# Optimization experiments

Measured on AMD Instinct MI355X. Metric: run time of the kernel, lower is better.

The kernel has to match this reference:

```python
import math
import jax, jax.numpy as jnp
from jax import lax

D_MODEL = 1024
BATCH = 8
SEQ = 2048
DEPTH = 4
DEC_BATCH = 128
DEC_SEQ = 8
PAST_LEN = 16384

SSD_HEAD_DIM = 64
SSD_HEADS = D_MODEL // SSD_HEAD_DIM
SSD_INNER = SSD_HEADS * SSD_HEAD_DIM
SSD_GROUPS = 2
SSD_STATE = 128
SSD_CONV = 4
SSD_CHUNK = 128
SSD_CONV_DIM = SSD_INNER + 2 * SSD_GROUPS * SSD_STATE
DT_MIN = 0.001
DT_MAX = 0.1
SGU_WIDTH = D_MODEL // 2
SGU_GROUPS = 4
SGU_CHUNK = 128
SGU_GW = SGU_WIDTH // SGU_GROUPS
POOL_WIDTH = D_MODEL // 2
POOL_WINDOWS = (2, 4, 8, 16)
POOL_GROUPS = len(POOL_WINDOWS)
POOL_GW = POOL_WIDTH // POOL_GROUPS
POOL_BUF = max(POOL_WINDOWS) - 1
D_FF = -(-8 * D_MODEL // (3 * 256)) * 256
PLE_DIM = 256
N_BRANCH = 3
EPS = 1e-6
O_Z = 0
O_XBC = O_Z + SSD_INNER
O_DT = O_XBC + SSD_CONV_DIM
O_UV = O_DT + SSD_HEADS
O_POOL = O_UV + 2 * SGU_WIDTH
O_GATE = O_POOL + POOL_WIDTH
IN_DIM = O_GATE + N_BRANCH * D_MODEL


def rmsnorm(x, g):
    xf = x.astype(jnp.float32)
    y = xf * lax.rsqrt(jnp.mean(xf * xf, axis=-1, keepdims=True) + EPS)
    return (y * g.astype(jnp.float32)).astype(x.dtype)


def segsum(a):
    cs = jnp.cumsum(a, axis=-1)
    diff = cs[..., :, None] - cs[..., None, :]
    T = a.shape[-1]
    mask = jnp.tril(jnp.ones((T, T), dtype=bool))
    return jnp.where(mask, diff, -jnp.inf)


def ssd_scan(xdt, da, b, c, h0):
    n, L, H, P = xdt.shape
    G, N = b.shape[2], b.shape[3]
    R = H // G
    Q = min(SSD_CHUNK, L)
    Lp = -(-L // Q) * Q
    pad = Lp - L
    if pad:
        pw = ((0, 0), (0, pad), (0, 0), (0, 0))
        xdt = jnp.pad(xdt, pw)
        b = jnp.pad(b, pw)
        c = jnp.pad(c, pw)
        da = jnp.pad(da, ((0, 0), (0, pad), (0, 0)))
    nc = Lp // Q
    X = xdt.reshape(n, nc, Q, G, R, P)
    A = da.reshape(n, nc, Q, G, R).transpose(0, 3, 4, 1, 2)
    Bc = b.reshape(n, nc, Q, G, N)
    Cc = c.reshape(n, nc, Q, G, N)
    A_cs = jnp.cumsum(A, axis=-1)
    Lmat = jnp.exp(segsum(A))
    CB = jnp.einsum('bclgn,bcsgn->bgcls', Cc, Bc)
    y_diag = jnp.einsum('bgrcls,bcsgrp->bclgrp', CB[:, :, None] * Lmat, X)
    decay_states = jnp.exp(A_cs[..., -1:] - A_cs)
    states = jnp.einsum('bclgn,bgrcl,bclgrp->bcgrpn', Bc, decay_states, X)
    states = jnp.concatenate([h0.reshape(n, 1, G, R, P, N), states], axis=1)
    chunk_tot = jnp.pad(A_cs[..., -1], ((0, 0), (0, 0), (0, 0), (1, 0)))
    decay_chunk = jnp.exp(segsum(chunk_tot))
    new_states = jnp.einsum('bgrzc,bcgrpn->bzgrpn', decay_chunk, states)
    prev_states, final = new_states[:, :-1], new_states[:, -1]
    y_off = jnp.einsum('bclgn,bcgrpn,bgrcl->bclgrp', Cc, prev_states, jnp.exp(A_cs))
    y = (y_diag + y_off).reshape(n, Lp, H, P)[:, :L]
    return y, final.reshape(n, H, P, N)


def ssd_branch(z, xbc, dt_raw, conv_buf, h0, conv_w, conv_b, dt_bias, a_log, d_skip, norm_g):
    n, L, _ = xbc.shape
    dtype = xbc.dtype
    f32 = jnp.float32
    xp = jnp.concatenate([conv_buf.astype(dtype), xbc], axis=1)
    new_conv = xp[:, -(SSD_CONV - 1):]
    acc = xp[:, 0:L] * conv_w[0]
    for k in range(1, SSD_CONV):
        acc = acc + xp[:, k:k + L] * conv_w[k]
    xbc_c = jax.nn.silu((acc + conv_b).astype(f32))
    xs = xbc_c[..., :SSD_INNER].reshape(n, L, SSD_HEADS, SSD_HEAD_DIM)
    bs = xbc_c[..., SSD_INNER:SSD_INNER + SSD_GROUPS * SSD_STATE].reshape(n, L, SSD_GROUPS, SSD_STATE)
    cs = xbc_c[..., SSD_INNER + SSD_GROUPS * SSD_STATE:].reshape(n, L, SSD_GROUPS, SSD_STATE)
    dt = jax.nn.softplus(dt_raw.astype(f32) + dt_bias.astype(f32))
    a = -jnp.exp(a_log.astype(f32))
    y, h_last = ssd_scan(xs * dt[..., None], dt * a, bs, cs, h0.astype(f32))
    y = y + d_skip.astype(f32)[:, None] * xs
    y = y.reshape(n, L, SSD_INNER) * jax.nn.silu(z.astype(f32))
    yg = y.reshape(n, L, SSD_GROUPS, SSD_INNER // SSD_GROUPS)
    yg = yg * lax.rsqrt(jnp.mean(yg * yg, axis=-1, keepdims=True) + EPS)
    y = yg.reshape(n, L, SSD_INNER) * norm_g.astype(f32)
    return y.astype(dtype), new_conv, h_last.astype(h0.dtype)


def sgu_branch(uv, ln_g, ln_b, w_sp, b_sp):
    n, L, _ = uv.shape
    dtype = uv.dtype
    f32 = jnp.float32
    a = jax.nn.gelu(uv.astype(f32))
    u, v = a[..., :SGU_WIDTH], a[..., SGU_WIDTH:]
    mu = jnp.mean(v, axis=-1, keepdims=True)
    var = jnp.mean(jnp.square(v - mu), axis=-1, keepdims=True)
    vn = (v - mu) * lax.rsqrt(var + EPS) * ln_g.astype(f32) + ln_b.astype(f32)
    Lp = -(-L // SGU_CHUNK) * SGU_CHUNK
    vp = jnp.pad(vn, ((0, 0), (0, Lp - L), (0, 0)))
    vc = vp.reshape(n, Lp // SGU_CHUNK, SGU_CHUNK, SGU_GROUPS, SGU_GW)
    wm = w_sp.astype(f32) * jnp.tril(jnp.ones((SGU_CHUNK, SGU_CHUNK), f32))
    s = jnp.einsum('gts,bcsgd->bctgd', wm, vc) + b_sp.astype(f32).T[None, None, :, :, None]
    s = s.reshape(n, Lp, SGU_WIDTH)[:, :L]
    return (u * s).astype(dtype), vn.astype(dtype)


def pool_branch(xc, buf, start, pool_w, pool_scale):
    n, L, C = xc.shape
    f32 = jnp.float32
    xf = xc.astype(f32)
    xp = jnp.concatenate([buf.astype(f32), xf], axis=1)
    new_buf = xp[:, -POOL_BUF:].astype(xc.dtype)
    cs = jnp.concatenate([jnp.zeros((n, 1, C), f32), jnp.cumsum(xp, axis=1)], axis=1)
    pos = start + jnp.arange(L)
    means = []
    for g, w in enumerate(POOL_WINDOWS):
        sl = slice(g * POOL_GW, (g + 1) * POOL_GW)
        hi = cs[:, POOL_BUF + 1:POOL_BUF + 1 + L, sl]
        lo = cs[:, POOL_BUF + 1 - w:POOL_BUF + 1 - w + L, sl]
        cnt = jnp.minimum(pos + 1, w).astype(f32)
        means.append((hi - lo) / cnt[None, :, None])
    pooled = jnp.concatenate(means, axis=-1)
    d = (pooled - xf).reshape(n, L, POOL_GROUPS, POOL_GW)
    y = jnp.einsum('blgc,gcd->blgd', d, pool_w.astype(f32)).reshape(n, L, C) * pool_scale.astype(f32)
    return y.astype(xc.dtype), new_buf


def trunk(x, p, conv_state, ssm_state, pool_state, start, W):
    (norm_mix, w_in, conv_w, conv_b, dt_bias, a_log, d_skip, ssd_norm, sgu_ln_g, sgu_ln_b,
     w_spatial, b_spatial, pool_w, pool_scale, w_br_a, w_br_b, w_br_c, w_out, norm_ffn,
     w_gate_up, w_down, norm_ple, w_ple_gate, w_ple_up, final_norm) = W
    n, L, _ = x.shape
    v_from = ((start + L - 1) // SGU_CHUNK) * SGU_CHUNK - start
    convs, ssms, pools, vrows = [], [], [], []
    for i in range(DEPTH):
        h = rmsnorm(x, norm_mix[i])
        proj = h @ w_in[i]
        ya, c_new, s_new = ssd_branch(proj[..., O_Z:O_XBC], proj[..., O_XBC:O_DT], proj[..., O_DT:O_UV],
                                      conv_state[i], ssm_state[i], conv_w[i], conv_b[i], dt_bias[i],
                                      a_log[i], d_skip[i], ssd_norm[i])
        yb, v_new = sgu_branch(proj[..., O_UV:O_POOL], sgu_ln_g[i], sgu_ln_b[i], w_spatial[i], b_spatial[i])
        yc, p_new = pool_branch(proj[..., O_POOL:O_GATE], pool_state[i], start, pool_w[i], pool_scale[i])
        g = jax.nn.sigmoid(proj[..., O_GATE:].astype(jnp.float32)).astype(x.dtype)
        merged = (g[..., :D_MODEL] * (ya @ w_br_a[i])
                  + g[..., D_MODEL:2 * D_MODEL] * (yb @ w_br_b[i])
                  + g[..., 2 * D_MODEL:] * (yc @ w_br_c[i]))
        x = x + merged @ w_out[i]
        h = rmsnorm(x, norm_ffn[i])
        gu = h @ w_gate_up[i]
        x = x + (jax.nn.silu(gu[..., :D_FF]) * gu[..., D_FF:]) @ w_down[i]
        h = rmsnorm(x, norm_ple[i])
        x = x + (p[i] @ w_ple_up[i]) * jax.nn.sigmoid(h @ w_ple_gate[i])
        convs.append(c_new)
        ssms.append(s_new)
        pools.append(p_new)
        vrows.append(v_new[:, v_from:])
    y = rmsnorm(x, final_norm)
    return y, jnp.stack(convs), jnp.stack(ssms), jnp.stack(pools), jnp.stack(vrows)


def setup_inputs(seed: int = 0) -> dict:
    key = jax.random.key(seed)
    keys = list(jax.random.split(key, 32))
    f32 = jnp.float32

    def nrm(k, shape, scale):
        return jax.random.normal(k, shape, f32) * scale

    x_prompt = nrm(keys[0], (BATCH, SEQ, D_MODEL), 1.0)
    x_sample = nrm(keys[1], (DEC_BATCH, DEC_SEQ, D_MODEL), 1.0)
    state_conv = nrm(keys[2], (DEPTH, DEC_BATCH, SSD_CONV - 1, SSD_CONV_DIM), 1.0)
    state_ssm = nrm(keys[3], (DEPTH, DEC_BATCH, SSD_HEADS, SSD_HEAD_DIM, SSD_STATE), 0.3)
    state_pool = nrm(keys[4], (DEPTH, DEC_BATCH, POOL_BUF, POOL_WIDTH), 1.0)
    p_prompt = nrm(keys[5], (DEPTH, BATCH, SEQ, PLE_DIM), 1.0)
    p_sample = nrm(keys[6], (DEPTH, DEC_BATCH, DEC_SEQ, PLE_DIM), 1.0)
    norm_mix = 1.0 + nrm(keys[7], (DEPTH, D_MODEL), 0.02)
    w_in = nrm(keys[8], (DEPTH, D_MODEL, IN_DIM), D_MODEL ** -0.5)
    conv_w = nrm(keys[9], (DEPTH, SSD_CONV, SSD_CONV_DIM), SSD_CONV ** -0.5)
    conv_b = nrm(keys[10], (DEPTH, SSD_CONV_DIM), 0.02)
    dt0 = jnp.exp(jax.random.uniform(keys[11], (DEPTH, SSD_HEADS), f32, math.log(DT_MIN), math.log(DT_MAX)))
    dt_bias = dt0 + jnp.log(-jnp.expm1(-dt0))
    a_log = jnp.log(jax.random.uniform(keys[12], (DEPTH, SSD_HEADS), f32, 1.0, 16.0))
    d_skip = 1.0 + nrm(keys[13], (DEPTH, SSD_HEADS), 0.02)
    ssd_norm = 1.0 + nrm(keys[14], (DEPTH, SSD_INNER), 0.02)
    sgu_ln_g = 1.0 + nrm(keys[15], (DEPTH, SGU_WIDTH), 0.02)
    sgu_ln_b = nrm(keys[16], (DEPTH, SGU_WIDTH), 0.02)
    w_spatial = nrm(keys[17], (DEPTH, SGU_GROUPS, SGU_CHUNK, SGU_CHUNK), SGU_CHUNK ** -0.5)
# ... rest of the reference not shown
```

## Files before the change

### kernel.hip

```cpp
#include <hip/hip_runtime.h>
#include <hip/hip_cooperative_groups.h>
#include <cstdio>
namespace cg = cooperative_groups;

#define LAS __attribute__((address_space(3)))
typedef unsigned short bf16_t;
typedef unsigned char uchar;
typedef short bf16x8 __attribute__((ext_vector_type(8)));
typedef float f32x4 __attribute__((ext_vector_type(4)));
typedef unsigned u32x4 __attribute__((ext_vector_type(4)));
typedef unsigned u32x2 __attribute__((ext_vector_type(2)));

#ifndef MULTI_LAUNCH
#define MULTI_LAUNCH 0
#endif

constexpr int MT = 17408, MPR = 16384, DM = 1024, NPROJ = 7168, NIN = 7424, DFF = 2816;
constexpr float EPS = 1e-6f;
constexpr int NTHR = 512;
constexpr int LDS_BYTES = 141312;
constexpr int C_Z = 0, C_XBC = 1024, C_U = 2560, C_V = 3072, C_POOL = 3584, C_GA = 4096, C_GB = 5120, C_GC = 6144;
constexpr size_t al256(size_t x) { return (x + 255) & ~(size_t)255; }
constexpr size_t WS_WIN = 0;
constexpr size_t WS_WBR = WS_WIN + (size_t)4 * NIN * 1024 * 2;
constexpr size_t WS_WOUT = WS_WBR + (size_t)4 * 1024 * 2048 * 2;
constexpr size_t WS_WGU = WS_WOUT + (size_t)4 * 1024 * 1024 * 2;
constexpr size_t WS_WDN = WS_WGU + (size_t)4 * 5632 * 1024 * 2;
constexpr size_t WS_WPG = WS_WDN + (size_t)4 * 1024 * 2816 * 2;
constexpr size_t WS_WPU = WS_WPG + (size_t)4 * 1024 * 1024 * 2;
constexpr size_t WS_X = WS_WPU + (size_t)4 * 1024 * 256 * 2;
constexpr size_t WS_XN = WS_X + (size_t)MT * 1024 * 4;
constexpr size_t WS_RSS = WS_XN + (size_t)MT * 1024 * 2;
constexpr size_t WS_PROJ = al256(WS_RSS + (size_t)13 * MT * 16 * 4);
constexpr size_t WS_DT = WS_PROJ + (size_t)MT * NPROJ * 2;
constexpr size_t WS_Y = WS_DT + (size_t)MT * 16 * 4;
constexpr size_t WS_SSQ = WS_Y + (size_t)MT * 2048 * 2;
constexpr size_t WS_MRG = WS_SSQ + (size_t)MT * 16 * 4;
constexpr size_t WS_ACT = WS_MRG + (size_t)MT * 1024 * 2;
constexpr size_t WS_UP = WS_ACT + (size_t)MT * DFF * 2;
constexpr size_t WS_PBF = WS_UP + (size_t)4 * MT * 1024 * 2;
constexpr size_t WS_XN2 = WS_PBF + (size_t)4 * MT * 256 * 2;
constexpr size_t WS_BAR = WS_XN2 + (size_t)MT * 1024 * 2;
constexpr size_t WS_END = WS_BAR + 16384;
constexpr size_t O_Y = 0;
constexpr size_t O_CONVP = (size_t)MT * 1024;
constexpr size_t O_SSMP = O_CONVP + (size_t)4 * 8 * 3 * 1536;
constexpr size_t O_POOLP = O_SSMP + (size_t)4 * 8 * 16 * 64 * 128;
constexpr size_t O_VP = O_POOLP + (size_t)4 * 8 * 15 * 512;
constexpr size_t O_CONVS = O_VP + (size_t)4 * 8 * 128 * 512;
constexpr size_t O_SSMS = O_CONVS + (size_t)4 * 128 * 3 * 1536;
constexpr size_t O_POOLS = O_SSMS + (size_t)4 * 128 * 16 * 64 * 128;
constexpr size_t O_VS = O_POOLS + (size_t)4 * 128 * 15 * 512;
constexpr size_t O_END = O_VS + (size_t)4 * 128 * 8 * 512;

struct Params {
    const float* in[32];
    float* out;
    uchar* ws;
    int ph_lo, ph_hi;
};
enum { I_XP = 0, I_XS, I_SCONV, I_SSSM, I_SPOOL, I_PP, I_PS, I_NMIX, I_WIN, I_CONVW, I_CONVB, I_DTB, I_ALOG, I_DSKIP, I_SSDN, I_LNG, I_LNB, I_WSP, I_BSP,
       I_POOLW, I_POOLS, I_WBRA, I_WBRB, I_WBRC, I_WOUT, I_NFFN, I_WGU, I_WDN, I_NPLE, I_WPG, I_WPU, I_FN };


__device__ __forceinline__ int launder_s(int i) { asm volatile("" : "+s"(i)); return i; }
__device__ __forceinline__ int launder_v(int i) { asm volatile("" : "+v"(i)); return i; }
template <class T> __device__ __forceinline__ T* launder_p(T* p) { asm volatile("" : "+s"(p)); return p; }
__device__ __forceinline__ size_t launder_z() { size_t z = 0; asm volatile("" : "+s"(z)); return z; }
typedef const float __attribute__((address_space(1)))* gcf_t;
#define PIN(i) ((const float*)(gcf_t)(P.in[launder_s(i)]))
#define TIDX launder_v((int)threadIdx.x)
#define BIDX launder_s((int)blockIdx.x)
#define GDIM launder_s((int)gridDim.x)
__device__ __forceinline__ unsigned cvt_pk_bf16(float lo, float hi) { unsigned r; asm("v_cvt_pk_bf16_f32 %0, %1, %2" : "=v"(r) : "v"(lo), "v"(hi)); return r; }
__device__ __forceinline__ float bf_lo(unsigned w) { return __uint_as_float(w << 16); }
__device__ __forceinline__ float bf_hi(unsigned w) { return __uint_as_float(w & 0xffff0000u); }
__device__ __forceinline__ float bf1(bf16_t b) { return __uint_as_float(((unsigned)b) << 16); }
__device__ __forceinline__ float frcp(float x) { return __builtin_amdgcn_rcpf(x); }
__device__ __forceinline__ float sigmoidf_(float x) { return frcp(1.0f + __expf(-x)); }
__device__ __forceinline__ float siluf_(float x) { return x * sigmoidf_(x); }
__device__ __forceinline__ float gelu_tanh(float x) { const float u = 1.5957691216057308f * (x + 0.044715f * x * x * x); return x * sigmoidf_(u); }
__device__ __forceinline__ float softplusf_(float x) { return x > 20.f ? x : log1pf(__expf(x)); }
__device__ __forceinline__ float shx(float v, int m) { return __shfl_xor(v, m, 64); }

__device__ __forceinline__ float rownorm(const float* rssp, int row) {
    const f32x4 a = *(const f32x4*)(rssp + (size_t)row * 16), b = *(const f32x4*)(rssp + (size_t)row * 16 + 4), c = *(const f32x4*)(rssp + (size_t)row * 16 + 8), d = *(const f32x4*)(rssp + (size_t)row * 16 + 12);
    const float s = ((a[0] + a[1]) + (a[2] + a[3])) + ((b[0] + b[1]) + (b[2] + b[3])) + ((c[0] + c[1]) + (c[2] + c[3])) + ((d[0] + d[1]) + (d[2] + d[3]));
    return rsqrtf(s * (1.0f / 1024.0f) + EPS);
}
constexpr int BM = 256, BK = 64, HALF = 128, HTB = HALF * BK * 2, NXCD = 8, WGM = 8;
__device__ __forceinline__ int lds_byte(int r, int c) { const int st = (r >> 4) * 2 + (c >> 5), rr = r & 15, cc = c & 31, ob = rr * 64 + cc * 2; return st * 1024 + (ob ^ (((ob >> 9) & 1) << 5)); }
__device__ __forceinline__ void stage_rc(int b, int& R, int& C) { const int st = b / 1024, sb = b % 1024, swz = sb ^ (((sb >> 9) & 1) << 5); R = (st >> 1) * 16 + swz / 64; C = (st & 1) * 32 + (swz % 64) / 2; }

struct Unit { int pm, pn, seg, lay; };
enum { EPI_UP = 0, EPI_P1, EPI_P3, EPI_P4, EPI_P5, EPI_P6, EPI_P7 };

struct GPh {
    const bf16_t* A; const bf16_t* Bt; int lda, ldb, K, nM, nN, nseg, nlay; size_t a_lay, b_lay;
    int G, c;
    const float* rss; float* rss_next; const float* gnext; float* X; bf16_t* XN; bf16_t* O; float* DT; const bf16_t* PROJ; const float* SSQ; const bf16_t* UPB;
    __device__ __forceinline__ bool next(int i, Unit& u) const {
        const int tiles = nM * nN; const long L = (long)(i / nseg) * G + c; if (L >= (long)tiles * nlay) return false;
        u.seg = i % nseg; u.lay = (int)(L / tiles); int wgid = (int)(L % tiles);
        { const int q = tiles / NXCD, r = tiles % NXCD, xcd = wgid % NXCD, off = wgid / NXCD; wgid = (xcd < r ? xcd * (q + 1) : r * (q + 1) + (xcd - r) * q) + off; }
        const int nig = WGM * nN, gid = wgid / nig, fm = gid * WGM, gsz = (nM - fm) < WGM ? (nM - fm) : WGM;
        u.pm = fm + ((wgid % nig) % gsz); u.pn = (wgid % nig) / gsz; return true;
    }
    __device__ __forceinline__ const char* pa(const Unit& u) const { return (const char*)(A + u.lay * a_lay + (size_t)u.pm * BM * lda + (size_t)u.seg * K); }
    __device__ __forceinline__ const char* pb(const Unit& u) const { return (const char*)(Bt + u.lay * b_lay + (size_t)u.pn * BM * ldb + (size_t)u.seg * K); }
};

__device__ __forceinline__ void p3_rowscale(const GPh& P, const int row, const int seg, float& rs0, float& rs1) {
    rs0 = 1.f; rs1 = 1.f;
    if (seg < 2) { const f32x4 a0 = *(const f32x4*)(P.SSQ + (size_t)row * 16), a1 = *(const f32x4*)(P.SSQ + (size_t)row * 16 + 4), b0 = *(const f32x4*)(P.SSQ + (size_t)row * 16 + 8), b1 = *(const f32x4*)(P.SSQ + (size_t)row * 16 + 12);
        rs0 = rsqrtf((a0[0] + a0[1] + a0[2] + a0[3] + a1[0] + a1[1] + a1[2] + a1[3]) * (1.0f / 512.0f) + EPS);
// ... 307 lines not shown
        const int lane = tid & 63, wv = tid >> 6;
        float* X = (float*)(ws + WS_X); bf16_t* XN = (bf16_t*)(ws + WS_XN); float* RSS = (float*)(ws + WS_RSS);
        const float* g0 = PIN(I_NMIX);
        for (int row = bid * 8 + wv; row < MT; row += G * 8) {
            const float* src = row < MPR ? PIN(I_XP) + (size_t)row * 1024 : PIN(I_XS) + (size_t)(row - MPR) * 1024;
            float ss = 0.f;
#pragma unroll
            for (int i = 0; i < 4; ++i) { const int col = i * 256 + lane * 4; const f32x4 v = *(const f32x4*)(src + col); const f32x4 gg = *(const f32x4*)(g0 + col);
                *(f32x4*)(X + (size_t)row * 1024 + col) = v; ss += v[0] * v[0] + v[1] * v[1] + v[2] * v[2] + v[3] * v[3];
                u32x2 o; o.x = cvt_pk_bf16(v[0] * gg[0], v[1] * gg[1]); o.y = cvt_pk_bf16(v[2] * gg[2], v[3] * gg[3]); *(u32x2*)(XN + (size_t)row * 1024 + col) = o; }
#pragma unroll
            for (int s = 1; s < 64; s <<= 1) ss += shx(ss, s);
            if (lane < 16) RSS[(size_t)row * 16 + lane] = lane == 0 ? ss : 0.f;
        }
    }
    {
        bf16_t* PBF = (bf16_t*)(ws + WS_PBF);
        const size_t n4 = (size_t)4 * MT * 256 / 4;
        for (size_t i = (size_t)bid * NTHR + tid; i < n4; i += (size_t)G * NTHR) {
            const size_t e = i * 4; const int l = (int)(e / ((size_t)MT * 256)); const size_t rem = e % ((size_t)MT * 256); const int row = (int)(rem >> 8), col = (int)(rem & 255);
            const float* src = row < MPR ? PIN(I_PP) + ((size_t)l * MPR + row) * 256 + col : PIN(I_PS) + ((size_t)l * 1024 + (row - MPR)) * 256 + col;
            const f32x4 v = *(const f32x4*)src; u32x2 o; o.x = cvt_pk_bf16(v[0], v[1]); o.y = cvt_pk_bf16(v[2], v[3]); *(u32x2*)(PBF + e) = o;
        }
    }
}

constexpr int L_CS = 0, L_BS = 34816, L_BDT = 69632, L_XT = 104448, L_SB = 121856, L_SC = 139264;
__device__ __forceinline__ int xbc_chan(int cc, int h, int g) { return cc < 64 ? h * 64 + cc : (cc < 192 ? 1024 + g * 128 + (cc - 64) : 1280 + g * 128 + (cc - 192)); }

__device__ __forceinline__ void ssd_prompt(LAS uchar* lds, const Params& P, int l, int b, int h) {
    const int tid = TIDX, lane = tid & 63, w = tid >> 6, fr = lane & 15, fq = lane >> 4, g = h >> 3;
    const bf16_t* PROJ = (const bf16_t*)((P.ws + launder_z()) + WS_PROJ); const float* DT = (const float*)((P.ws + launder_z()) + WS_DT);
    bf16_t* Y = (bf16_t*)((P.ws + launder_z()) + WS_Y); float* SSQ = (float*)((P.ws + launder_z()) + WS_SSQ);
    LAS float* acs = (LAS float*)(lds + L_SC); LAS float* dtv = acs + 128; LAS float* eacs = acs + 256; LAS float* decdt = acs + 384;
    const float a_h = -__expf(PIN(I_ALOG)[l * 16 + h]), dtb = PIN(I_DTB)[l * 16 + h], Dh = PIN(I_DSKIP)[l * 16 + h];
    f32x4 S[4];
#pragma unroll
    for (int i = 0; i < 4; ++i) S[i] = (f32x4){0.f, 0.f, 0.f, 0.f};
    const int cg = tid % 40, rsg = tid / 40; const int ch = xbc_chan(cg * 8, h, g);
    for (int c = 0; c < 16; ++c) {
        const int grow0 = b * 2048 + c * 128;
        __syncthreads();
        if (w == 0) {
            const float r0 = DT[(size_t)(grow0 + 2 * lane) * 16 + h], r1 = DT[(size_t)(grow0 + 2 * lane + 1) * 16 + h];
            const float d0 = softplusf_(r0 + dtb), d1 = softplusf_(r1 + dtb); const float a0 = d0 * a_h, a1 = d1 * a_h;
            float inc = a0 + a1;
#pragma unroll
            for (int s = 1; s < 64; s <<= 1) { const float o = __shfl_up(inc, s, 64); if (lane >= s) inc += o; }
            const float tot = __shfl(inc, 63, 64); const float c1 = inc, c0 = inc - a1;
            acs[2 * lane] = c0; acs[2 * lane + 1] = c1; dtv[2 * lane] = d0; dtv[2 * lane + 1] = d1;
            eacs[2 * lane] = __expf(c0); eacs[2 * lane + 1] = __expf(c1); decdt[2 * lane] = __expf(tot - c0) * d0; decdt[2 * lane + 1] = __expf(tot - c1) * d1;
        }
        __syncthreads();
        if (tid < 320) {
    float cw[4][8], cbv[8];
#pragma unroll
        for (int k = 0; k < 4; ++k) { const f32x4 a = *(const f32x4*)(PIN(I_CONVW) + (size_t)(l * 4 + k) * 1536 + ch), cc = *(const f32x4*)(PIN(I_CONVW) + (size_t)(l * 4 + k) * 1536 + ch + 4);
            cw[k][0] = a[0]; cw[k][1] = a[1]; cw[k][2] = a[2]; cw[k][3] = a[3]; cw[k][4] = cc[0]; cw[k][5] = cc[1]; cw[k][6] = cc[2]; cw[k][7] = cc[3]; }
        const f32x4 a = *(const f32x4*)(PIN(I_CONVB) + (size_t)l * 1536 + ch), cc = *(const f32x4*)(PIN(I_CONVB) + (size_t)l * 1536 + ch + 4);
        cbv[0] = a[0]; cbv[1] = a[1]; cbv[2] = a[2]; cbv[3] = a[3]; cbv[4] = cc[0]; cbv[5] = cc[1]; cbv[6] = cc[2]; cbv[7] = cc[3];
            const int lr0 = rsg * 16;
            float hx[3][8];
#pragma unroll
            for (int k = 0; k < 3; ++k) { const int pos = c * 128 + lr0 - 3 + k;
                u32x4 v = (u32x4){0u, 0u, 0u, 0u}; if (pos >= 0) v = *(const u32x4*)(PROJ + (size_t)(b * 2048 + pos) * NPROJ + C_XBC + ch);
                hx[k][0] = bf_lo(v.x); hx[k][1] = bf_hi(v.x); hx[k][2] = bf_lo(v.y); hx[k][3] = bf_hi(v.y); hx[k][4] = bf_lo(v.z); hx[k][5] = bf_hi(v.z); hx[k][6] = bf_lo(v.w); hx[k][7] = bf_hi(v.w); }
#pragma unroll 1
            for (int hh = 0; hh < 4; ++hh) {
            u32x4 rv[4];
#pragma unroll
            for (int k = 0; k < 4; ++k) rv[k] = *(const u32x4*)(PROJ + (size_t)(grow0 + lr0 + 4 * hh + k) * NPROJ + C_XBC + ch);
#pragma unroll
            for (int t2 = 0; t2 < 2; ++t2) {
                const int lr = lr0 + 4 * hh + 2 * t2;
                const u32x4 v0 = rv[2 * t2], v1 = rv[2 * t2 + 1];
                float x0[8], x1[8], o0[8], o1[8];
                x0[0] = bf_lo(v0.x); x0[1] = bf_hi(v0.x); x0[2] = bf_lo(v0.y); x0[3] = bf_hi(v0.y); x0[4] = bf_lo(v0.z); x0[5] = bf_hi(v0.z); x0[6] = bf_lo(v0.w); x0[7] = bf_hi(v0.w);
                x1[0] = bf_lo(v1.x); x1[1] = bf_hi(v1.x); x1[2] = bf_lo(v1.y); x1[3] = bf_hi(v1.y); x1[4] = bf_lo(v1.z); x1[5] = bf_hi(v1.z); x1[6] = bf_lo(v1.w); x1[7] = bf_hi(v1.w);
#pragma unroll
                for (int j = 0; j < 8; ++j) {
                    o0[j] = siluf_(cbv[j] + cw[0][j] * hx[0][j] + cw[1][j] * hx[1][j] + cw[2][j] * hx[2][j] + cw[3][j] * x0[j]);
                    o1[j] = siluf_(cbv[j] + cw[0][j] * hx[1][j] + cw[1][j] * hx[2][j] + cw[2][j] * x0[j] + cw[3][j] * x1[j]);
                    hx[0][j] = hx[2][j]; hx[1][j] = x0[j]; hx[2][j] = x1[j]; }
                if (cg < 8) {
#pragma unroll
                    for (int j = 0; j < 8; ++j) *(LAS unsigned*)(lds + L_XT + (cg * 8 + j) * PB + lr * 2) = cvt_pk_bf16(o0[j], o1[j]);
                } else if (cg < 24) {
                    const int n0 = (cg - 8) * 8; const float s0 = decdt[lr], s1 = decdt[lr + 1];
                    u32x4 q; q.x = cvt_pk_bf16(o0[0], o0[1]); q.y = cvt_pk_bf16(o0[2], o0[3]); q.z = cvt_pk_bf16(o0[4], o0[5]); q.w = cvt_pk_bf16(o0[6], o0[7]); *(LAS u32x4*)(lds + L_BS + lr * PB + n0 * 2) = q;
                    q.x = cvt_pk_bf16(o1[0], o1[1]); q.y = cvt_pk_bf16(o1[2], o1[3]); q.z = cvt_pk_bf16(o1[4], o1[5]); q.w = cvt_pk_bf16(o1[6], o1[7]); *(LAS u32x4*)(lds + L_BS + (lr + 1) * PB + n0 * 2) = q;
#pragma unroll
                    for (int j = 0; j < 8; ++j) *(LAS unsigned*)(lds + L_BDT + (n0 + j) * PB + lr * 2) = cvt_pk_bf16(o0[j] * s0, o1[j] * s1);
                } else {
                    const int n0 = (cg - 24) * 8;
                    u32x4 q; q.x = cvt_pk_bf16(o0[0], o0[1]); q.y = cvt_pk_bf16(o0[2], o0[3]); q.z = cvt_pk_bf16(o0[4], o0[5]); q.w = cvt_pk_bf16(o0[6], o0[7]); *(LAS u32x4*)(lds + L_CS + lr * PB + n0 * 2) = q;
                    q.x = cvt_pk_bf16(o1[0], o1[1]); q.y = cvt_pk_bf16(o1[2], o1[3]); q.z = cvt_pk_bf16(o1[4], o1[5]); q.w = cvt_pk_bf16(o1[6], o1[7]); *(LAS u32x4*)(lds + L_CS + (lr + 1) * PB + n0 * 2) = q;
                }
            }
            }
        }
        __syncthreads();
        {
            f32x4 cb[8];
#pragma unroll
            for (int i = 0; i < 8; ++i) cb[i] = (f32x4){0.f, 0.f, 0.f, 0.f};
            wmma<8, 4>(lds + L_CS + w * 16 * PB, lds + L_BS, PB, cb, fr, fq);
            __syncthreads();
            const int lrow = 16 * w + fr; const float al = acs[lrow];
#pragma unroll
            for (int ni = 0; ni < 8; ++ni) { const int s0 = ni * 16 + 4 * fq; float mv[4];
#pragma unroll
                for (int e = 0; e < 4; ++e) { const int s = s0 + e; const float dd = fminf(al - acs[s], 0.f); mv[e] = (s <= lrow) ? cb[ni][e] * __expf(dd) * dtv[s] : 0.f; }
                u32x2 o; o.x = cvt_pk_bf16(mv[0], mv[1]); o.y = cvt_pk_bf16(mv[2], mv[3]); *(LAS u32x2*)(lds + L_BS + lrow * PB + s0 * 2) = o; }
        }
        {
            f32x4 y[4];
#pragma unroll
            for (int i = 0; i < 4; ++i) y[i] = (f32x4){0.f, 0.f, 0.f, 0.f};
            const int lrow = 16 * w + fr;
            if (c > 0) { wmma<4, 4>(lds + L_CS + w * 16 * PB, lds + L_SB, PB, y, fr, fq); const float ea = eacs[lrow];
#pragma unroll
                for (int i = 0; i < 4; ++i) y[i] = y[i] * ea; }
            wmma<4, 4>(lds + L_BS + w * 16 * PB, lds + L_XT, PB, y, fr, fq);
            const int row = grow0 + lrow; float ssq = 0.f;
#pragma unroll
            for (int ni = 0; ni < 4; ++ni) { const int p0 = ni * 16 + 4 * fq;
                const u32x2 zz = *(const u32x2*)(PROJ + (size_t)row * NPROJ + C_Z + h * 64 + p0);
                const f32x4 ng = *(const f32x4*)(PIN(I_SSDN) + (size_t)l * 1024 + h * 64 + p0);
                float zf[4] = {bf_lo(zz.x), bf_hi(zz.x), bf_lo(zz.y), bf_hi(zz.y)}; float ov[4];
#pragma unroll
                for (int e = 0; e < 4; ++e) { const float xs = bf1(*(const LAS bf16_t*)(lds + L_XT + (p0 + e) * PB + lrow * 2)); const float v = (y[ni][e] + Dh * xs) * siluf_(zf[e]); ssq += v * v; ov[e] = v * ng[e]; }
                u32x2 o; o.x = cvt_pk_bf16(ov[0], ov[1]); o.y = cvt_pk_bf16(ov[2], ov[3]); *(u32x2*)(Y + (size_t)row * 2048 + h * 64 + p0) = o; }
            ssq += shx(ssq, 16); ssq += shx(ssq, 32);
            if (fq == 0) SSQ[(size_t)row * 16 + h] = ssq;
        }
        __syncthreads();
        {
            const float et = eacs[127];
#pragma unroll
            for (int i = 0; i < 4; ++i) S[i] = S[i] * et;
            wmma<4, 4>(lds + L_XT + (w >> 1) * 16 * PB, lds + L_BDT + (w & 1) * 64 * PB, PB, S, fr, fq);
            const int p = (w >> 1) * 16 + fr;
#pragma unroll
            for (int ni = 0; ni < 4; ++ni) { const int n0 = (w & 1) * 64 + ni * 16 + 4 * fq; u32x2 o; o.x = cvt_pk_bf16(S[ni][0], S[ni][1]); o.y = cvt_pk_bf16(S[ni][2], S[ni][3]); *(LAS u32x2*)(lds + L_SB + p * PB + n0 * 2) = o; }
        }
    }
    {
        float* dst = (P.out + launder_z()) + O_SSMP + ((size_t)((l * 8 + b) * 16 + h) * 64) * 128; const int p = (w >> 1) * 16 + fr;
#pragma unroll
        for (int ni = 0; ni < 4; ++ni) { const int n0 = (w & 1) * 64 + ni * 16 + 4 * fq; *(f32x4*)(dst + (size_t)p * 128 + n0) = S[ni]; }
    }
}

__device__ __forceinline__ void ssd_sample(LAS uchar* lds, const Params& P, int l, int b, int hp) {
    const int tid = TIDX, half = tid >> 8, t8 = tid & 255, h = hp * 2 + half, g = h >> 3;
    const bf16_t* PROJ = (const bf16_t*)((P.ws + launder_z()) + WS_PROJ); const float* DT = (const float*)((P.ws + launder_z()) + WS_DT);
    bf16_t* Y = (bf16_t*)((P.ws + launder_z()) + WS_Y); float* SSQ = (float*)((P.ws + launder_z()) + WS_SSQ);
    LAS float* xs = (LAS float*)(lds + half * 16384); LAS float* Bv = xs + 512; LAS float* Cv = xs + 1536; LAS float* sdt = xs + 2560; LAS float* sdec = xs + 2568; LAS float* yv = xs + 2576;
    const int row0 = MPR + b * 8;
    __syncthreads();
    for (int cc = t8; cc < 320; cc += 256) {
        const int ch = xbc_chan(cc, h, g);
        float xv[11];
#pragma unroll
        for (int k = 0; k < 3; ++k) xv[k] = PIN(I_SCONV)[((size_t)(l * 128 + b) * 3 + k) * 1536 + ch];
#pragma unroll
        for (int t = 0; t < 8; ++t) xv[3 + t] = bf1(PROJ[(size_t)(row0 + t) * NPROJ + C_XBC + ch]);
        const float w0 = PIN(I_CONVW)[(size_t)(l * 4 + 0) * 1536 + ch], w1 = PIN(I_CONVW)[(size_t)(l * 4 + 1) * 1536 + ch], w2 = PIN(I_CONVW)[(size_t)(l * 4 + 2) * 1536 + ch], w3 = PIN(I_CONVW)[(size_t)(l * 4 + 3) * 1536 + ch];
        const float cb = PIN(I_CONVB)[(size_t)l * 1536 + ch];
#pragma unroll
        for (int t = 0; t < 8; ++t) { const float o = siluf_(cb + w0 * xv[t] + w1 * xv[t + 1] + w2 * xv[t + 2] + w3 * xv[t + 3]);
            if (cc < 64) xs[t * 64 + cc]= o; else if (cc < 192) Bv[t * 128 + cc - 64] = o; else Cv[t * 128 + cc - 192] = o; }
    }
    if (t8 < 8) { const float d = softplusf_(DT[(size_t)(row0 + t8) * 16 + h] + PIN(I_DTB)[l * 16 + h]); sdt[t8] = d; sdec[t8] = __expf(-d * __expf(PIN(I_ALOG)[l * 16 + h])); }
    __syncthreads();
    const int l16 = t8 & 15, pr = t8 >> 4;
    const float* hin = PIN(I_SSSM) + ((size_t)((l * 128 + b) * 16 + h) * 64) * 128;
    float* hout = (P.out + launder_z()) + O_SSMS + ((size_t)((l * 128 + b) * 16 + h) * 64) * 128;
    f32x4 hs[4][2];
// ... 202 lines not shown
#define XB_XGEN(j)  (2304 + 64 * (j))
#define XB_TOP      3328
#define XB_TOPGEN   3392
#define XCD_BAR_WORDS 3456
#define XB_SPIN_CAP (1u << 20)
__device__ __forceinline__ unsigned xb_ld(unsigned* p)              { return __hip_atomic_load(p, __ATOMIC_RELAXED, __HIP_MEMORY_SCOPE_AGENT); }
__device__ __forceinline__ unsigned xb_add(unsigned* p, unsigned v) { return __hip_atomic_fetch_add(p, v, __ATOMIC_RELAXED, __HIP_MEMORY_SCOPE_AGENT); }
__device__ __forceinline__ unsigned xb_xcc_id() { return (unsigned)__builtin_amdgcn_s_getreg((3 << 11) | 20) & 0xFu; }
#define XB_SPIN(cond, bar) do { unsigned _sp = 0; while (cond) { __builtin_amdgcn_s_sleep(1); \
    if ((++_sp & 255u) == 0u) { if (xb_ld(&(bar)[XB_TMO])) break; if (_sp > XB_SPIN_CAP) { atomicAdd(&(bar)[XB_TMO], 1u); break; } } } } while (0)
struct XcdBarrier { unsigned* bar; unsigned x; volatile LAS unsigned* st; };
__device__ __forceinline__ XcdBarrier xcd_barrier_post(unsigned* bar, volatile LAS unsigned* st) {
    XcdBarrier b; b.bar = bar; b.x = xb_xcc_id(); b.st = st;
    if (threadIdx.x == 0) (void)xb_add(&bar[XB_XCNT(b.x)], 1u);
    return b;
}
__device__ __forceinline__ void xcd_barrier_complete(unsigned* bar, unsigned x, unsigned& nloc, unsigned& nx) {
    const unsigned G = gridDim.x * gridDim.y * gridDim.z;
    unsigned sum, cnt, mine, sp = 0u;
    for (;;) {
        sum = 0u; cnt = 0u; mine = 0u;
#pragma unroll
        for (unsigned j = 0; j < 16; ++j) { const unsigned c = xb_ld(&bar[XB_XCNT(j)]); sum += c; cnt += (c > 0u) ? 1u : 0u; mine = (j == x) ? c : mine; }
        if (sum == G) break;
        __builtin_amdgcn_s_sleep(1);
        if ((++sp & 255u) == 0u) { if (xb_ld(&bar[XB_TMO])) break; if (sp > XB_SPIN_CAP) { atomicAdd(&bar[XB_TMO], 1u); break; } }
    }
    nloc = mine > 0u ? mine : 1u; nx = cnt > 0u ? cnt : 1u;
}
__device__ __forceinline__ void xcd_barrier(const XcdBarrier& b) {
    asm volatile("s_waitcnt vmcnt(0)" ::: "memory");
    __syncthreads();
    if (threadIdx.x == 0) {
        unsigned* bar = b.bar;
        __builtin_amdgcn_s_waitcnt(0);
        unsigned nloc = b.st[0], nx = b.st[1];
        if (nloc == 0u) { xcd_barrier_complete(bar, b.x, nloc, nx); b.st[0] = nloc; b.st[1] = nx; }
        const unsigned old = xb_add(&bar[XB_XSUB(b.x)], 1u);
        const unsigned gen = old / nloc;
        if (old + 1u == (gen + 1u) * nloc) {
            __builtin_amdgcn_fence(__ATOMIC_RELEASE, "agent");
            asm volatile("s_waitcnt vmcnt(0)" ::: "memory");
            const unsigned og = xb_add(&bar[XB_TOP], 1u);
            const unsigned tg = og / nx;
            if (og + 1u == (tg + 1u) * nx) xb_add(&bar[XB_TOPGEN], 1u);
            else XB_SPIN(xb_ld(&bar[XB_TOPGEN]) == tg, bar);
            __builtin_amdgcn_fence(__ATOMIC_ACQUIRE, "agent");
            xb_add(&bar[XB_XGEN(b.x)], 1u);
            asm volatile("s_waitcnt vmcnt(0)" ::: "memory");
        } else {
            XB_SPIN(xb_ld(&bar[XB_XGEN(b.x)]) == gen, bar);
            __builtin_amdgcn_fence(__ATOMIC_ACQUIRE, "agent");
            asm volatile("s_waitcnt vmcnt(0)" ::: "memory");
        }
    }
    __syncthreads();
}

__device__ __forceinline__ void run_phase(LAS uchar* lds, const Params& P, int ph) {
    uchar* ws = (P.ws + launder_z());
    float* RSS = (float*)(ws + WS_RSS);
    if (ph == 0) { phase_pre(lds, P); return; }
    if (ph == 30) {
        const int tid = TIDX, lane = tid & 63, wv = tid >> 6; const float* X = (const float*)(ws + WS_X); const float* fg = PIN(I_FN);
        for (int row = BIDX * 8 + wv; row < MT; row += GDIM * 8) { const float r = rownorm(RSS + (size_t)12 * MT * 16, row);
#pragma unroll
            for (int i = 0; i < 4; ++i) { const int col = i * 256 + lane * 4; const f32x4 v = *(const f32x4*)(X + (size_t)row * 1024 + col), gg = *(const f32x4*)(fg + col);
                *(f32x4*)((P.out + launder_z()) + O_Y + (size_t)row * 1024 + col) = (f32x4){v[0] * r * gg[0], v[1] * r * gg[1], v[2] * r * gg[2], v[3] * r * gg[3]}; } }
        return; }
    const int l = ph >= 2 ? (ph - 2) / 7 : 0, s = ph >= 2 ? (ph - 2) % 7 : -1;
    if (s == 1) { phase_mixer(lds, P, l); return; }
    bf16_t* xn_cur = (bf16_t*)(ws + ((l & 1) ? WS_XN2 : WS_XN)); bf16_t* xn_alt = (bf16_t*)(ws + ((l & 1) ? WS_XN : WS_XN2));
#define GINIT GPh g; g.G = GDIM; g.c = BIDX; g.nseg = 1; g.nlay = 1; g.a_lay = 0; g.b_lay = 0; g.nM = MT / 256; \
    g.rss = nullptr; g.rss_next = nullptr; g.gnext = nullptr; g.X = (float*)(ws + WS_X); g.XN = xn_alt; g.O = nullptr; g.DT = (float*)(ws + WS_DT); \
    g.PROJ = (const bf16_t*)(ws + WS_PROJ); g.SSQ = (const float*)(ws + WS_SSQ); g.UPB = nullptr; \
    g.A = xn_cur; g.lda = 1024; g.ldb = 1024; g.K = 1024; g.nN = 4;
    switch (s) {
    case -1: { GINIT g.A = (const bf16_t*)(ws + WS_PBF); g.Bt = (const bf16_t*)(ws + WS_WPU); g.lda = 256; g.ldb = 256; g.K = 256; g.nlay = 4; g.a_lay = (size_t)MT * 256; g.b_lay = (size_t)1024 * 256;
        g.O = (bf16_t*)(ws + WS_UP); gemm_phase<EPI_UP>(lds, g); } break;
    case 0: { GINIT g.Bt = (const bf16_t*)(ws + WS_WIN) + (size_t)l * NIN * 1024; g.nN = NIN / 256;
        g.rss = RSS + (size_t)(3 * l) * MT * 16; g.O = (bf16_t*)(ws + WS_PROJ); gemm_phase<EPI_P1>(lds, g); } break;
    case 2: { GINIT g.A = (const bf16_t*)(ws + WS_Y); g.Bt = (const bf16_t*)(ws + WS_WBR) + (size_t)l * 1024 * 2048; g.lda = 2048; g.ldb = 2048; g.K = 512; g.nseg = 4;
        g.O = (bf16_t*)(ws + WS_MRG); g.nM = 64; gemm_phase<EPI_P3>(lds, g); mini_gemm<EPI_P3>(lds, g); } break;
    case 3: { GINIT g.A = (const bf16_t*)(ws + WS_MRG); g.Bt = (const bf16_t*)(ws + WS_WOUT) + (size_t)l * 1024 * 1024;
// ... 68 lines not shown
```

Before: 6.321 ms.

## Software-pipeline SSD prompt chunk prep: double-buffer scalars and prefetch next conv

Restructures the SSD prompt scan so the dt softplus/cumsum scalars and the causal conv for chunk c+1 are computed after chunk c's scan work into a second LDS scalar buffer. This removes a barrier-separated prep stage at the start of each chunk. The conv is remapped so each wave handles 2 rows per lane across all 320 channel groups, with double-buffered global loads. The z gate loads are hoisted before the matmuls, softplus is rewritten with a cheaper stable form, and barrier-index registers are laundered to scalar. LDS grows slightly for the second scalar buffer.

```diff
diff --git a/kernel.hip b/kernel.hip
--- a/kernel.hip
+++ b/kernel.hip
@@ -18,7 +18,7 @@
 constexpr int MT = 17408, MPR = 16384, DM = 1024, NPROJ = 7168, NIN = 7424, DFF = 2816;
 constexpr float EPS = 1e-6f;
 constexpr int NTHR = 512;
-constexpr int LDS_BYTES = 141312;
+constexpr int LDS_BYTES = 143360;
 constexpr int C_Z = 0, C_XBC = 1024, C_U = 2560, C_V = 3072, C_POOL = 3584, C_GA = 4096, C_GB = 5120, C_GC = 6144;
 constexpr size_t al256(size_t x) { return (x + 255) & ~(size_t)255; }
 constexpr size_t WS_WIN = 0;
@@ -80,7 +80,11 @@
 __device__ __forceinline__ float sigmoidf_(float x) { return frcp(1.0f + __expf(-x)); }
 __device__ __forceinline__ float siluf_(float x) { return x * sigmoidf_(x); }
 __device__ __forceinline__ float gelu_tanh(float x) { const float u = 1.5957691216057308f * (x + 0.044715f * x * x * x); return x * sigmoidf_(u); }
-__device__ __forceinline__ float softplusf_(float x) { return x > 20.f ? x : log1pf(__expf(x)); }
+__device__ __forceinline__ float softplusf_(float x) {
+    const float e = __expf(-fabsf(x));
+    const float l = e < 0.03f ? e * (1.0f - e * (0.5f - e * (0.33333334f - e * 0.25f))) : __logf(1.0f + e);
+    return fmaxf(x, 0.f) + l;
+}
 __device__ __forceinline__ float shx(float v, int m) { return __shfl_xor(v, m, 64); }
 
 __device__ __forceinline__ float rownorm(const float* rssp, int row) {
@@ -454,102 +458,89 @@
     const int tid = TIDX, lane = tid & 63, w = tid >> 6, fr = lane & 15, fq = lane >> 4, g = h >> 3;
     const bf16_t* PROJ = (const bf16_t*)((P.ws + launder_z()) + WS_PROJ); const float* DT = (const float*)((P.ws + launder_z()) + WS_DT);
     bf16_t* Y = (bf16_t*)((P.ws + launder_z()) + WS_Y); float* SSQ = (float*)((P.ws + launder_z()) + WS_SSQ);
-    LAS float* acs = (LAS float*)(lds + L_SC); LAS float* dtv = acs + 128; LAS float* eacs = acs + 256; LAS float* decdt = acs + 384;
     const float a_h = -__expf(PIN(I_ALOG)[l * 16 + h]), dtb = PIN(I_DTB)[l * 16 + h], Dh = PIN(I_DSKIP)[l * 16 + h];
     f32x4 S[4];
 #pragma unroll
     for (int i = 0; i < 4; ++i) S[i] = (f32x4){0.f, 0.f, 0.f, 0.f};
-    const int cg = tid % 40, rsg = tid / 40; const int ch = xbc_chan(cg * 8, h, g);
+    const int wu = __builtin_amdgcn_readfirstlane(w);
+    const bf16_t* xsrc = PROJ + (size_t)(b * 2048) * NPROJ + C_XBC;
+    const float* cwp = PIN(I_CONVW) + (size_t)l * 4 * 1536; const float* cbp = PIN(I_CONVB) + (size_t)l * 1536;
+    float dN0 = 0.f, dN1 = 0.f;
+#define SSD_LD1(cc, i, dst) do { const int ch_ = xbc_chan((8 * (i) + wu) * 8, h, g); \
+            _Pragma("unroll") for (int k = 0; k < 5; ++k) { const int pos = (cc) * 128 + 2 * lane - 3 + k; \
+                dst[k] = (u32x4){0u, 0u, 0u, 0u}; if (pos >= 0) dst[k] = *(const u32x4*)(xsrc + (size_t)pos * NPROJ + ch_); } } while (0)
+#define SSD_DTLOAD(cc) do { if (w == 0) { dN0 = DT[(size_t)(b * 2048 + (cc) * 128 + 2 * lane) * 16 + h]; dN1 = DT[(size_t)(b * 2048 + (cc) * 128 + 2 * lane + 1) * 16 + h]; } } while (0)
+#define SSD_SCAL(sb) do { if (w == 0) { LAS float* acs_ = (LAS float*)(lds + L_SC + (sb) * 2048); \
+            const float d0 = softplusf_(dN0 + dtb), d1 = softplusf_(dN1 + dtb); const float a0 = d0 * a_h, a1 = d1 * a_h; float inc = a0 + a1; \
+            _Pragma("unroll") for (int s = 1; s < 64; s <<= 1) { const float o = __shfl_up(inc, s, 64); if (lane >= s) inc += o; } \
+            const float tot = __shfl(inc, 63, 64); const float c1 = inc, c0 = inc - a1; \
+            acs_[2 * lane] = c0; acs_[2 * lane + 1] = c1; acs_[128 + 2 * lane] = d0; acs_[128 + 2 * lane + 1] = d1; \
+            acs_[256 + 2 * lane] = __expf(c0); acs_[256 + 2 * lane + 1] = __expf(c1); acs_[384 + 2 * lane] = __expf(tot - c0) * d0; acs_[384 + 2 * lane + 1] = __expf(tot - c1) * d1; } } while (0)
+#define SSD_CONV(sb, cc) do { const int lr = 2 * launder_v(lane); const LAS float* decdt_ = (const LAS float*)(lds + L_SC + (sb) * 2048) + 384; \
+        u32x4 xr[2][5]; SSD_LD1(cc, 0, xr[0]); \
+        _Pragma("unroll") for (int i = 0; i < 5; ++i) { const int cgx = 8 * i + wu; const int ch_ = xbc_chan(cgx * 8, h, g); \
+            if (i < 4) SSD_LD1(cc, i + 1, xr[(i + 1) & 1]); \
+            float xf[5][8]; \
+            _Pragma("unroll") for (int k = 0; k < 5; ++k) { const u32x4 v = xr[i & 1][k]; \
+                xf[k][0] = bf_lo(v.x); xf[k][1] = bf_hi(v.x); xf[k][2] = bf_lo(v.y); xf[k][3] = bf_hi(v.y); xf[k][4] = bf_lo(v.z); xf[k][5] = bf_hi(v.z); xf[k][6] = bf_lo(v.w); xf[k][7] = bf_hi(v.w); } \
+            float o0[8], o1[8]; \
+            _Pragma("unroll") for (int j = 0; j < 8; ++j) { \
+                const float w0 = cwp[ch_ + j], w1 = cwp[1536 + ch_ + j], w2 = cwp[3072 + ch_ + j], w3 = cwp[4608 + ch_ + j]; \
+                const float bb = cbp[ch_ + j]; \
+                o0[j] = siluf_(bb + w0 * xf[0][j] + w1 * xf[1][j] + w2 * xf[2][j] + w3 * xf[3][j]); \
+                o1[j] = siluf_(bb + w0 * xf[1][j] + w1 * xf[2][j] + w2 * xf[3][j] + w3 * xf[4][j]); } \
+            if (cgx < 8) { _Pragma("unroll") for (int j = 0; j < 8; ++j) *(LAS unsigned*)(lds + L_XT + (cgx * 8 + j) * PB + lr * 2) = cvt_pk_bf16(o0[j], o1[j]); } \
+            else if (cgx < 24) { const int n0 = (cgx - 8) * 8; const float s0 = decdt_[lr], s1 = decdt_[lr + 1]; \
+                u32x4 q; q.x = cvt_pk_bf16(o0[0], o0[1]); q.y = cvt_pk_bf16(o0[2], o0[3]); q.z = cvt_pk_bf16(o0[4], o0[5]); q.w = cvt_pk_bf16(o0[6], o0[7]); *(LAS u32x4*)(lds + L_BS + lr * PB + n0 * 2) = q; \
+                q.x = cvt_pk_bf16(o1[0], o1[1]); q.y = cvt_pk_bf16(o1[2], o1[3]); q.z = cvt_pk_bf16(o1[4], o1[5]); q.w = cvt_pk_bf16(o1[6], o1[7]); *(LAS u32x4*)(lds + L_BS + (lr + 1) * PB + n0 * 2) = q; \
+                _Pragma("unroll") for (int j = 0; j < 8; ++j) *(LAS unsigned*)(lds + L_BDT + (n0 + j) * PB + lr * 2) = cvt_pk_bf16(o0[j] * s0, o1[j] * s1); } \
+            else { const int n0 = (cgx - 24) * 8; \
+                u32x4 q; q.x = cvt_pk_bf16(o0[0], o0[1]); q.y = cvt_pk_bf16(o0[2], o0[3]); q.z = cvt_pk_bf16(o0[4], o0[5]); q.w = cvt_pk_bf16(o0[6], o0[7]); *(LAS u32x4*)(lds + L_CS + lr * PB + n0 * 2) = q; \
+                q.x = cvt_pk_bf16(o1[0], o1[1]); q.y = cvt_pk_bf16(o1[2], o1[3]); q.z = cvt_pk_bf16(o1[4], o1[5]); q.w = cvt_pk_bf16(o1[6], o1[7]); *(LAS u32x4*)(lds + L_CS + (lr + 1) * PB + n0 * 2) = q; } } } while (0)
+
+    __syncthreads();
+    SSD_DTLOAD(0);
+    SSD_SCAL(0);
+    __syncthreads();
+    SSD_CONV(0, 0);
+#pragma unroll 1
     for (int c = 0; c < 16; ++c) {
-        const int grow0 = b * 2048 + c * 128;
+        const int grow0 = b * 2048 + c * 128, sb = c & 1;
+        LAS float* acs = (LAS float*)(lds + L_SC + sb * 2048); LAS float* dtv = acs + 128; LAS float* eacs = acs + 256;
         __syncthreads();
-        if (w == 0) {
-            const float r0 = DT[(size_t)(grow0 + 2 * lane) * 16 + h], r1 = DT[(size_t)(grow0 + 2 * lane + 1) * 16 + h];
-            const float d0 = softplusf_(r0 + dtb), d1 = softplusf_(r1 + dtb); const float a0 = d0 * a_h, a1 = d1 * a_h;
-            float inc = a0 + a1;
-#pragma unroll
-            for (int s = 1; s < 64; s <<= 1) { const float o = __shfl_up(inc, s, 64); if (lane >= s) inc += o; }
-            const float tot = __shfl(inc, 63, 64); const float c1 = inc, c0 = inc - a1;
-            acs[2 * lane] = c0; acs[2 * lane + 1] = c1; dtv[2 * lane] = d0; dtv[2 * lane + 1] = d1;
-            eacs[2 * lane] = __expf(c0); eacs[2 * lane + 1] = __expf(c1); decdt[2 * lane] = __expf(tot - c0) * d0; decdt[2 * lane + 1] = __expf(tot - c1) * d1;
-        }
-        __syncthreads();
-        if (tid < 320) {
-    float cw[4][8], cbv[8];
-#pragma unroll
-        for (int k = 0; k < 4; ++k) { const f32x4 a = *(const f32x4*)(PIN(I_CONVW) + (size_t)(l * 4 + k) * 1536 + ch), cc = *(const f32x4*)(PIN(I_CONVW) + (size_t)(l * 4 + k) * 1536 + ch + 4);
-            cw[k][0] = a[0]; cw[k][1] = a[1]; cw[k][2] = a[2]; cw[k][3] = a[3]; cw[k][4] = cc[0]; cw[k][5] = cc[1]; cw[k][6] = cc[2]; cw[k][7] = cc[3]; }
-        const f32x4 a = *(const f32x4*)(PIN(I_CONVB) + (size_t)l * 1536 + ch), cc = *(const f32x4*)(PIN(I_CONVB) + (size_t)l * 1536 + ch + 4);
-        cbv[0] = a[0]; cbv[1] = a[1]; cbv[2] = a[2]; cbv[3] = a[3]; cbv[4] = cc[0]; cbv[5] = cc[1]; cbv[6] = cc[2]; cbv[7] = cc[3];
-            const int lr0 = rsg * 16;
-            float hx[3][8];
-#pragma unroll
-            for (int k = 0; k < 3; ++k) { const int pos = c * 128 + lr0 - 3 + k;
-                u32x4 v = (u32x4){0u, 0u, 0u, 0u}; if (pos >= 0) v = *(const u32x4*)(PROJ + (size_t)(b * 2048 + pos) * NPROJ + C_XBC + ch);
-                hx[k][0] = bf_lo(v.x); hx[k][1] = bf_hi(v.x); hx[k][2] = bf_lo(v.y); hx[k][3] = bf_hi(v.y); hx[k][4] = bf_lo(v.z); hx[k][5] = bf_hi(v.z); hx[k][6] = bf_lo(v.w); hx[k][7] = bf_hi(v.w); }
-#pragma unroll 1
-            for (int hh = 0; hh < 4; ++hh) {
-            u32x4 rv[4];
-#pragma unroll
-            for (int k = 0; k < 4; ++k) rv[k] = *(const u32x4*)(PROJ + (size_t)(grow0 + lr0 + 4 * hh + k) * NPROJ + C_XBC + ch);
-#pragma unroll
-            for (int t2 = 0; t2 < 2; ++t2) {
-                const int lr = lr0 + 4 * hh + 2 * t2;
-                const u32x4 v0 = rv[2 * t2], v1 = rv[2 * t2 + 1];
-                float x0[8], x1[8], o0[8], o1[8];
-                x0[0] = bf_lo(v0.x); x0[1] = bf_hi(v0.x); x0[2] = bf_lo(v0.y); x0[3] = bf_hi(v0.y); x0[4] = bf_lo(v0.z); x0[5] = bf_hi(v0.z); x0[6] = bf_lo(v0.w); x0[7] = bf_hi(v0.w);
-                x1[0] = bf_lo(v1.x); x1[1] = bf_hi(v1.x); x1[2] = bf_lo(v1.y); x1[3] = bf_hi(v1.y); x1[4] = bf_lo(v1.z); x1[5] = bf_hi(v1.z); x1[6] = bf_lo(v1.w); x1[7] = bf_hi(v1.w);
-#pragma unroll
-                for (int j = 0; j < 8; ++j) {
-                    o0[j] = siluf_(cbv[j] + cw[0][j] * hx[0][j] + cw[1][j] * hx[1][j] + cw[2][j] * hx[2][j] + cw[3][j] * x0[j]);
-                    o1[j] = siluf_(cbv[j] + cw[0][j] * hx[1][j] + cw[1][j] * hx[2][j] + cw[2][j] * x0[j] + cw[3][j] * x1[j]);
-                    hx[0][j] = hx[2][j]; hx[1][j] = x0[j]; hx[2][j] = x1[j]; }
-                if (cg < 8) {
-#pragma unroll
-                    for (int j = 0; j < 8; ++j) *(LAS unsigned*)(lds + L_XT + (cg * 8 + j) * PB + lr * 2) = cvt_pk_bf16(o0[j], o1[j]);
-                } else if (cg < 24) {
-                    const int n0 = (cg - 8) * 8; const float s0 = decdt[lr], s1 = decdt[lr + 1];
-                    u32x4 q; q.x = cvt_pk_bf16(o0[0], o0[1]); q.y = cvt_pk_bf16(o0[2], o0[3]); q.z = cvt_pk_bf16(o0[4], o0[5]); q.w = cvt_pk_bf16(o0[6], o0[7]); *(LAS u32x4*)(lds + L_BS + lr * PB + n0 * 2) = q;
-                    q.x = cvt_pk_bf16(o1[0], o1[1]); q.y = cvt_pk_bf16(o1[2], o1[3]); q.z = cvt_pk_bf16(o1[4], o1[5]); q.w = cvt_pk_bf16(o1[6], o1[7]); *(LAS u32x4*)(lds + L_BS + (lr + 1) * PB + n0 * 2) = q;
-#pragma unroll
-                    for (int j = 0; j < 8; ++j) *(LAS unsigned*)(lds + L_BDT + (n0 + j) * PB + lr * 2) = cvt_pk_bf16(o0[j] * s0, o1[j] * s1);
-                } else {
-                    const int n0 = (cg - 24) * 8;
-                    u32x4 q; q.x = cvt_pk_bf16(o0[0], o0[1]); q.y = cvt_pk_bf16(o0[2], o0[3]); q.z = cvt_pk_bf16(o0[4], o0[5]); q.w = cvt_pk_bf16(o0[6], o0[7]); *(LAS u32x4*)(lds + L_CS + lr * PB + n0 * 2) = q;
-                    q.x = cvt_pk_bf16(o1[0], o1[1]); q.y = cvt_pk_bf16(o1[2], o1[3]); q.z = cvt_pk_bf16(o1[4], o1[5]); q.w = cvt_pk_bf16(o1[6], o1[7]); *(LAS u32x4*)(lds + L_CS + (lr + 1) * PB + n0 * 2) = q;
-                }
-            }
-            }
-        }
-        __syncthreads();
+        if (c < 15) SSD_DTLOAD(c + 1);
+        const int lrow = 16 * w + fr, row = grow0 + lrow;
+        u32x2 zz[4];
+#pragma unroll
+        for (int ni = 0; ni < 4; ++ni) zz[ni] = *(const u32x2*)(PROJ + (size_t)row * NPROJ + C_Z + h * 64 + ni * 16 + 4 * fq);
+        if (c < 15) SSD_SCAL(sb ^ 1);
         {
             f32x4 cb[8];
 #pragma unroll
             for (int i = 0; i < 8; ++i) cb[i] = (f32x4){0.f, 0.f, 0.f, 0.f};
             wmma<8, 4>(lds + L_CS + w * 16 * PB, lds + L_BS, PB, cb, fr, fq);
             __syncthreads();
-            const int lrow = 16 * w + fr; const float al = acs[lrow];
+            const float al = acs[lrow];
 #pragma unroll
             for (int ni = 0; ni < 8; ++ni) { const int s0 = ni * 16 + 4 * fq; float mv[4];
 #pragma unroll
                 for (int e = 0; e < 4; ++e) { const int s = s0 + e; const float dd = fminf(al - acs[s], 0.f); mv[e] = (s <= lrow) ? cb[ni][e] * __expf(dd) * dtv[s] : 0.f; }
                 u32x2 o; o.x = cvt_pk_bf16(mv[0], mv[1]); o.y = cvt_pk_bf16(mv[2], mv[3]); *(LAS u32x2*)(lds + L_BS + lrow * PB + s0 * 2) = o; }
         }
+        __syncthreads();
         {
             f32x4 y[4];
 #pragma unroll
             for (int i = 0; i < 4; ++i) y[i] = (f32x4){0.f, 0.f, 0.f, 0.f};
-            const int lrow = 16 * w + fr;
             if (c > 0) { wmma<4, 4>(lds + L_CS + w * 16 * PB, lds + L_SB, PB, y, fr, fq); const float ea = eacs[lrow];
 #pragma unroll
                 for (int i = 0; i < 4; ++i) y[i] = y[i] * ea; }
             wmma<4, 4>(lds + L_BS + w * 16 * PB, lds + L_XT, PB, y, fr, fq);
-            const int row = grow0 + lrow; float ssq = 0.f;
+            float ssq = 0.f;
 #pragma unroll
             for (int ni = 0; ni < 4; ++ni) { const int p0 = ni * 16 + 4 * fq;
-                const u32x2 zz = *(const u32x2*)(PROJ + (size_t)row * NPROJ + C_Z + h * 64 + p0);
                 const f32x4 ng = *(const f32x4*)(PIN(I_SSDN) + (size_t)l * 1024 + h * 64 + p0);
-                float zf[4] = {bf_lo(zz.x), bf_hi(zz.x), bf_lo(zz.y), bf_hi(zz.y)}; float ov[4];
+                float zf[4] = {bf_lo(zz[ni].x), bf_hi(zz[ni].x), bf_lo(zz[ni].y), bf_hi(zz[ni].y)}; float ov[4];
 #pragma unroll
                 for (int e = 0; e < 4; ++e) { const float xs = bf1(*(const LAS bf16_t*)(lds + L_XT + (p0 + e) * PB + lrow * 2)); const float v = (y[ni][e] + Dh * xs) * siluf_(zf[e]); ssq += v * v; ov[e] = v * ng[e]; }
                 u32x2 o; o.x = cvt_pk_bf16(ov[0], ov[1]); o.y = cvt_pk_bf16(ov[2], ov[3]); *(u32x2*)(Y + (size_t)row * 2048 + h * 64 + p0) = o; }
@@ -566,7 +557,13 @@
 #pragma unroll
             for (int ni = 0; ni < 4; ++ni) { const int n0 = (w & 1) * 64 + ni * 16 + 4 * fq; u32x2 o; o.x = cvt_pk_bf16(S[ni][0], S[ni][1]); o.y = cvt_pk_bf16(S[ni][2], S[ni][3]); *(LAS u32x2*)(lds + L_SB + p * PB + n0 * 2) = o; }
         }
-    }
+        __syncthreads();
+        if (c < 15) SSD_CONV(sb ^ 1, c + 1);
+    }
+#undef SSD_LD1
+#undef SSD_DTLOAD
+#undef SSD_SCAL
+#undef SSD_CONV
     {
         float* dst = (P.out + launder_z()) + O_SSMP + ((size_t)((l * 8 + b) * 16 + h) * 64) * 128; const int p = (w >> 1) * 16 + fr;
 #pragma unroll
@@ -835,11 +832,11 @@
     asm volatile("s_waitcnt vmcnt(0)" ::: "memory");
     __syncthreads();
     if (threadIdx.x == 0) {
-        unsigned* bar = b.bar;
+        unsigned* bar = b.bar + launder_z(); const unsigned bx = (unsigned)launder_s((int)b.x);
         __builtin_amdgcn_s_waitcnt(0);
         unsigned nloc = b.st[0], nx = b.st[1];
-        if (nloc == 0u) { xcd_barrier_complete(bar, b.x, nloc, nx); b.st[0] = nloc; b.st[1] = nx; }
-        const unsigned old = xb_add(&bar[XB_XSUB(b.x)], 1u);
+        if (nloc == 0u) { xcd_barrier_complete(bar, bx, nloc, nx); b.st[0] = nloc; b.st[1] = nx; }
+        const unsigned old = xb_add(&bar[XB_XSUB(bx)], 1u);
         const unsigned gen = old / nloc;
         if (old + 1u == (gen + 1u) * nloc) {
             __builtin_amdgcn_fence(__ATOMIC_RELEASE, "agent");
@@ -849,10 +846,10 @@
             if (og + 1u == (tg + 1u) * nx) xb_add(&bar[XB_TOPGEN], 1u);
             else XB_SPIN(xb_ld(&bar[XB_TOPGEN]) == tg, bar);
             __builtin_amdgcn_fence(__ATOMIC_ACQUIRE, "agent");
-            xb_add(&bar[XB_XGEN(b.x)], 1u);
+            xb_add(&bar[XB_XGEN(bx)], 1u);
             asm volatile("s_waitcnt vmcnt(0)" ::: "memory");
         } else {
-            XB_SPIN(xb_ld(&bar[XB_XGEN(b.x)]) == gen, bar);
+            XB_SPIN(xb_ld(&bar[XB_XGEN(bx)]) == gen, bar);
             __builtin_amdgcn_fence(__ATOMIC_ACQUIRE, "agent");
             asm volatile("s_waitcnt vmcnt(0)" ::: "memory");
         }
```

Result: faster. 6.132 ms (-3.0%).
